# Kernel optimization log

Hardware: AMD Instinct MI355X
Metric: run time of the kernel (lower is better)

The kernel has to match this reference:

```python
"""Hybrid decoder trunk: DEPTH layers, each a Conformer-style macaron block whose token-mixing step
runs two mixers as parallel head groups (Hymba-style) on the same normalised input:
  group A: causal multi-scale pooling mixer (PoolFormer style; windows 2/4/8/16, cumulative-sum form)
  group B: multi-head latent attention (DeepSeek-V3 style; low-rank q and kv, decoupled rotary key)
Every sub-layer is pre-RMSNorm and adaLN-modulated (shift, scale, gate) by a per-sequence vector c.
Inputs:  x (BATCH, SEQ, D_MODEL) f32, c (BATCH, D_MODEL) f32, positions (BATCH, SEQ) int32, weights.
Output:  (BATCH, SEQ, D_MODEL).
"""
import math
import jax, jax.numpy as jnp
from jax import lax

D_MODEL = 1024
BATCH = 8
SEQ = 2048
DEPTH = 4

MIX_WIDTH = D_MODEL
POOL_WIDTH = MIX_WIDTH // 2
POOL_WINDOWS = (2, 4, 8, 16)
POOL_GROUPS = len(POOL_WINDOWS)
POOL_GC = POOL_WIDTH // POOL_GROUPS
N_HEADS = 4
QK_NOPE = 128
QK_ROPE = 64
V_HEAD = 128
QK_HEAD = QK_NOPE + QK_ROPE
MLA_WIDTH = N_HEADS * V_HEAD
Q_LORA = 384
KV_LORA = 256
ROPE_THETA = 10000.0
SOFTMAX_SCALE = 1.0 / math.sqrt(QK_HEAD)
Q_BLOCK = 128
IN_COLS = POOL_WIDTH + Q_LORA + KV_LORA + QK_ROPE
D_FF = 2816
N_SUBLAYERS = 3
EPS = 1e-6


def rms_norm(x, g):
    xf = x.astype(jnp.float32)
    y = xf * lax.rsqrt(jnp.mean(xf * xf, axis=-1, keepdims=True) + EPS)
    return (y * g.astype(jnp.float32)).astype(x.dtype)


def modulate(h, shift, scale):
    return h * (1 + scale[:, None, :]) + shift[:, None, :]


def swiglu(h, w_gate, w_up, w_down):
    return (jax.nn.silu(h @ w_gate) * (h @ w_up)) @ w_down


def rotate_half(x):
    x1, x2 = jnp.split(x, 2, axis=-1)
    return jnp.concatenate([-x2, x1], axis=-1)


def apply_rope(x, cos, sin):
    return x * cos + rotate_half(x) * sin


def causal_multiscale_pool(u, pool_w, pool_scale):
    B, S, C = u.shape
    cs = jnp.cumsum(u.astype(jnp.float32), axis=1)
    pos = jnp.arange(S)
    means = []
    for g, w in enumerate(POOL_WINDOWS):
        csg = cs[..., g * POOL_GC:(g + 1) * POOL_GC]
        lag = jnp.pad(csg, ((0, 0), (w, 0), (0, 0)))[:, :S]
        cnt = jnp.minimum(pos + 1, w).astype(jnp.float32)[None, :, None]
        means.append((csg - lag) / cnt)
    pooled = jnp.stack(means, axis=2).astype(u.dtype)
    diff = pooled - u.reshape(B, S, POOL_GROUPS, POOL_GC)
    y = jnp.einsum('bsgc,gcd->bsgd', diff, pool_w).reshape(B, S, C)
    return y * pool_scale


def mla_attention(cq, ckv, kr, q_a_norm, w_q_b, kv_a_norm, w_kv_b, cos, sin):
    B, S, _ = cq.shape
    q = (rms_norm(cq, q_a_norm) @ w_q_b).reshape(B, S, N_HEADS, QK_HEAD)
    q_nope, q_rope = q[..., :QK_NOPE], q[..., QK_NOPE:]
    q_rope = apply_rope(q_rope, cos[:, :, None, :], sin[:, :, None, :])
    kv = (rms_norm(ckv, kv_a_norm) @ w_kv_b).reshape(B, S, N_HEADS, QK_NOPE + V_HEAD)
    k_nope, v = kv[..., :QK_NOPE], kv[..., QK_NOPE:]
    k_rope = apply_rope(kr, cos, sin)

    nb = S // Q_BLOCK
    qn = q_nope.reshape(B, nb, Q_BLOCK, N_HEADS, QK_NOPE).transpose(1, 0, 3, 2, 4)
    qr = q_rope.reshape(B, nb, Q_BLOCK, N_HEADS, QK_ROPE).transpose(1, 0, 3, 2, 4)
    kn = k_nope.transpose(0, 2, 1, 3)
    vv = v.transpose(0, 2, 1, 3)
    kpos = jnp.arange(S)

    def block(args):
        qn_b, qr_b, i = args
        s = (jnp.einsum('bhqd,bhkd->bhqk', qn_b, kn)
             + jnp.einsum('bhqd,bkd->bhqk', qr_b, k_rope)).astype(jnp.float32) * SOFTMAX_SCALE
        qpos = i * Q_BLOCK + jnp.arange(Q_BLOCK)
        s = jnp.where(qpos[:, None] >= kpos[None, :], s, -jnp.inf)
        p = jax.nn.softmax(s, axis=-1).astype(vv.dtype)
        return jnp.einsum('bhqk,bhkd->bhqd', p, vv)

    o = lax.map(block, (qn, qr, jnp.arange(nb)))
    return o.transpose(1, 0, 3, 2, 4).reshape(B, S, MLA_WIDTH)


def setup_inputs(seed: int = 0) -> dict:
    key = jax.random.key(seed)
    ks = jax.random.split(key, 24)
    f32 = jnp.float32
    nrm = lambda k, shape, s: (jax.random.normal(k, shape, f32) * s)
    gain = lambda k, shape: 1.0 + 0.05 * jax.random.normal(k, shape, f32)
    D, F, L = D_MODEL, D_FF, DEPTH
    x = jax.random.normal(ks[0], (BATCH, SEQ, D), f32)
    c = jax.random.normal(ks[1], (BATCH, D), f32)
    positions = jnp.broadcast_to(jnp.arange(SEQ, dtype=jnp.int32)[None, :], (BATCH, SEQ))
    return {
        "x": x,
        "c": c,
        "positions": positions,
        "ada_w": nrm(ks[2], (L, D, 3 * N_SUBLAYERS * D), 0.5 * D ** -0.5),
        "ada_b": nrm(ks[3], (L, 3 * N_SUBLAYERS * D), 0.01),
        "ffn1_norm": gain(ks[4], (L, D)),
        "ffn1_w_gate": nrm(ks[5], (L, D, F), D ** -0.5),
        "ffn1_w_up": nrm(ks[6], (L, D, F), D ** -0.5),
        "ffn1_w_down": nrm(ks[7], (L, F, D), F ** -0.5),
        "mix_norm": gain(ks[8], (L, D)),
        "w_in": nrm(ks[9], (L, D, IN_COLS), D ** -0.5),
        "pool_w": nrm(ks[10], (L, POOL_GROUPS, POOL_GC, POOL_GC), POOL_GC ** -0.5),
        "pool_scale": gain(ks[11], (L, POOL_WIDTH)),
        "q_a_norm": gain(ks[12], (L, Q_LORA)),
        "w_q_b": nrm(ks[13], (L, Q_LORA, N_HEADS * QK_HEAD), Q_LORA ** -0.5),
        "kv_a_norm": gain(ks[14], (L, KV_LORA)),
        "w_kv_b": nrm(ks[15], (L, KV_LORA, N_HEADS * (QK_NOPE + V_HEAD)), KV_LORA ** -0.5),
        "w_out": nrm(ks[16], (L, MIX_WIDTH, D), MIX_WIDTH ** -0.5),
        "ffn2_norm": gain(ks[17], (L, D)),
        "ffn2_w_gate": nrm(ks[18], (L, D, F), D ** -0.5),
        "ffn2_w_up": nrm(ks[19], (L, D, F), D ** -0.5),
        "ffn2_w_down": nrm(ks[20], (L, F, D), F ** -0.5),
        "final_norm": gain(ks[21], (D,)),
    }


def reference(x, c, positions, ada_w, ada_b, ffn1_norm, ffn1_w_gate, ffn1_w_up, ffn1_w_down,
              mix_norm, w_in, pool_w, pool_scale, q_a_norm, w_q_b, kv_a_norm, w_kv_b, w_out,
              ffn2_norm, ffn2_w_gate, ffn2_w_up, ffn2_w_down, final_norm):
    inv_freq = 1.0 / (ROPE_THETA ** (jnp.arange(0, QK_ROPE, 2, dtype=jnp.float32) / QK_ROPE))
    ang = positions.astype(jnp.float32)[..., None] * inv_freq
    ang = jnp.concatenate([ang, ang], axis=-1)
    cos = jnp.cos(ang).astype(x.dtype)
    sin = jnp.sin(ang).astype(x.dtype)
    c_act = jax.nn.silu(c)

    for l in range(DEPTH):
        mod = c_act @ ada_w[l] + ada_b[l]
        (sh1, sc1, g1, sh2, sc2, g2, sh3, sc3, g3) = jnp.split(mod, 3 * N_SUBLAYERS, axis=-1)

        h = modulate(rms_norm(x, ffn1_norm[l]), sh1, sc1)
        x = x + 0.5 * g1[:, None, :] * swiglu(h, ffn1_w_gate[l], ffn1_w_up[l], ffn1_w_down[l])

        h = modulate(rms_norm(x, mix_norm[l]), sh2, sc2)
        z = h @ w_in[l]
        o1 = POOL_WIDTH
        o2 = o1 + Q_LORA
        o3 = o2 + KV_LORA
        y_pool = causal_multiscale_pool(z[..., :o1], pool_w[l], pool_scale[l])
        y_mla = mla_attention(z[..., o1:o2], z[..., o2:o3], z[..., o3:], q_a_norm[l], w_q_b[l],
                              kv_a_norm[l], w_kv_b[l], cos, sin)
        y = jnp.concatenate([y_pool, y_mla], axis=-1) @ w_out[l]
        x = x + g2[:, None, :] * y

        h = modulate(rms_norm(x, ffn2_norm[l]), sh3, sc3)
        x = x + 0.5 * g3[:, None, :] * swiglu(h, ffn2_w_gate[l], ffn2_w_up[l], ffn2_w_down[l])

    return rms_norm(x, final_norm)
```

## Files before the change

### kernel.hip

```cpp
#include <hip/hip_runtime.h>
#include <hip/hip_cooperative_groups.h>
#include <cstdio>
#include <cstdint>
namespace cg = cooperative_groups;

#ifndef MK_ONE_LAUNCH
#define MK_ONE_LAUNCH 1
#endif

#define LAS __attribute__((address_space(3)))
typedef unsigned short bf16_t;
typedef short bf16x8 __attribute__((ext_vector_type(8)));
typedef float f32x4 __attribute__((ext_vector_type(4)));
typedef float f32x2 __attribute__((ext_vector_type(2)));
typedef float f32x16 __attribute__((ext_vector_type(16)));
typedef unsigned u32x4 __attribute__((ext_vector_type(4)));
typedef unsigned u32x2 __attribute__((ext_vector_type(2)));
typedef __bf16 bf16x2_t __attribute__((ext_vector_type(2)));

constexpr int DM = 1024, NBATCH = 8, SEQ = 2048, TT = NBATCH * SEQ, DEPTH = 4, DFF = 2816;
constexpr int NINP = 1280;
constexpr int QLORA = 384, KVLORA = 256, NHEAD = 4, DQK = 192, DNOPE = 128, DROPE = 64, DVH = 128;
constexpr int MODW = 9 * DM;
constexpr float EPS = 1e-6f;
constexpr float QSCALE = 0.07216878364870322f * 1.4426950408889634f;

constexpr size_t MiB = 1u << 20;
constexpr size_t WL_BYTES = 40 * MiB;
constexpr size_t WO_GU1 = 0, WO_D1 = 11534336, WO_GU2 = 17301504, WO_D2 = 28835840, WO_IN = 34603008, WO_Q = 37224448, WO_K = 37814272,
                 WO_V = 38076416, WO_P = 38338560, WO_O = 38862848;
constexpr size_t WS_MOD = 160 * MiB, WS_COS = 162 * MiB, WS_SIN = 164 * MiB, WS_SSQ = 166 * MiB, WS_SSKV = 167 * MiB, WS_HN = 168 * MiB,
                 WS_ACT = 200 * MiB, WS_Z = 288 * MiB, WS_DIFF = 328 * MiB, WS_Q = 344 * MiB, WS_KN = 368 * MiB, WS_KR = 384 * MiB,
                 WS_VT = 386 * MiB, WS_Y = 402 * MiB, WS_END = 434 * MiB;

constexpr int NWAVES = 8, NTHREADS = 512;
constexpr int LDS_BYTES = 147456;

__device__ __forceinline__ unsigned cvtpk(float lo, float hi) { f32x2 v = {lo, hi}; bf16x2_t b = __builtin_convertvector(v, bf16x2_t); return __builtin_bit_cast(unsigned, b); }
__device__ __forceinline__ float bf2f(unsigned short h) { return __builtin_bit_cast(float, (unsigned)h << 16); }
__device__ __forceinline__ float wave_sum(float v) {
#pragma unroll
    for (int o = 1; o < 64; o <<= 1) v += __shfl_xor(v, o);
    return v;
}
__device__ __forceinline__ int lane_id_opaque() { int l; asm volatile("v_mbcnt_lo_u32_b32 %0, -1, 0\n\tv_mbcnt_hi_u32_b32 %0, -1, %0" : "=v"(l)); return l; }
__device__ __forceinline__ float silu_f(float x) { return x / (1.0f + __expf(-x)); }

namespace pg8 {
constexpr int BM = 256, BK = 64, HALF = 128, HTB = HALF * BK * 2, STAGE_BYTES = 8 * HTB, NXCD = 8, WGM = 8;
__host__ __device__ __forceinline__ int lds_byte(int r, int c) { const int st = (r >> 4) * 2 + (c >> 5), rr = r & 15, cc = c & 31, ob = rr * 64 + cc * 2; return st * 1024 + (ob ^ (((ob >> 9) & 1) << 5)); }
__host__ __device__ __forceinline__ void stage_rc(int b, int& R, int& C) { const int st = b / 1024, sb = b % 1024, swz = sb ^ (((sb >> 9) & 1) << 5); R = (st >> 1) * 16 + swz / 64; C = (st & 1) * 32 + (swz % 64) / 2; }
__host__ __device__ __forceinline__ int perm32(int rho) { const int n = rho >> 4, i = rho & 15; return 8 * (i >> 2) + 4 * n + (i & 3); }

struct Unit { int pm, pn; };
struct Gemm { const bf16_t* A; const bf16_t* Bt; int M, N, K, lda, ldb; };

struct StaticOrder {
    int nM, nN, nwg, G, c;
    __host__ __device__ void init(int M, int N, int G_, int c_) { nM = M / BM; nN = N / BM; nwg = nM * nN; G = G_; c = c_; }
    __host__ __device__ bool next(int i, Unit& u) const {
        const long L = (long)i * G + c; if (L >= nwg) return false;
        int wgid = (int)L; { const int q = nwg / NXCD, r = nwg % NXCD, xcd = wgid % NXCD, off = wgid / NXCD; wgid = (xcd < r ? xcd * (q + 1) : r * (q + 1) + (xcd - r) * q) + off; }
        const int nig = WGM * nN, gid = wgid / nig, fm = gid * WGM, gsz = (nM - fm) < WGM ? (nM - fm) : WGM;
        u.pm = fm + ((wgid % nig) % gsz); u.pn = (wgid % nig) / gsz; return true;
    }
};

template <class Epi, bool ALIGN_EPI>
__device__ __forceinline__ void gemm_phase(LAS unsigned char* lds, const Gemm g, const StaticOrder& S, const Epi& E, const int tid_l) {
    const int tid = tid_l, wid = __builtin_amdgcn_readfirstlane(tid >> 6), lane = tid & 63, wr = wid >> 2, wc = wid & 3, fr = lane & 15, fq = lane >> 4;
    const int K = g.K, nt = K / BK;
    unsigned voffA[2], voffB[2];
#pragma unroll
    for (int i = 0; i < 2; ++i) { int R, C; stage_rc(tid * 16 + i * 8192, R, C); const int Rb = Epi::PERM ? ((R & ~31) + perm32(R & 31)) : R;
        voffA[i] = (unsigned)(R * g.lda + C) * 2u; voffB[i] = (unsigned)(Rb * g.ldb + C) * 2u; }
    const size_t kstep = (size_t)(BK * 2);
    const size_t hstepA = (size_t)HALF * g.lda * 2, hstepB = (size_t)HALF * g.ldb * 2;
    const size_t tstepA = 2 * hstepA, tstepB = 2 * hstepB;
    const unsigned ldsw = (unsigned)wid * 1024u;
    const int aoff = lds_byte(wr * 64 + fr, fq * 8), boff = lds_byte(wc * 32 + fr, fq * 8);
#define PG8_SA(b, h) (((b) * 2 + (h)) * HTB)
#define PG8_SB(b, h) ((4 + (b) * 2 + (h)) * HTB)
#define PG8_STAGE(bufoff, gbase, voff) do { _Pragma("unroll") for (int _i = 0; _i < 2; ++_i) \
        __builtin_amdgcn_global_load_lds((const unsigned*)((const char*)(gbase) + (voff)[_i]), (LAS unsigned*)(lds + (bufoff) + ldsw + _i * 8192), 16, 0, 0); } while (0)
#define PG8_LDA(dst, b, h) do { _Pragma("unroll") for (int m = 0; m < 4; ++m) _Pragma("unroll") for (int k = 0; k < 2; ++k) dst[m][k] = *(const LAS bf16x8*)(lds + PG8_SA(b, h) + aoff + m * 2048 + k * 1024); } while (0)
#define PG8_LDB(dst, b, h) do { _Pragma("unroll") for (int n = 0; n < 2; ++n) _Pragma("unroll") for (int k = 0; k < 2; ++k) dst[n][k] = *(const LAS bf16x8*)(lds + PG8_SB(b, h) + boff + n * 2048 + k * 1024); } while (0)
#define PG8_MMA(ai, bj, At, Bt) do { __builtin_amdgcn_s_setprio(1); _Pragma("unroll") for (int m = 0; m < 4; ++m) _Pragma("unroll") for (int n = 0; n < 2; ++n) _Pragma("unroll") for (int k = 0; k < 2; ++k) \
        acc[ai][bj][m][n] = __builtin_amdgcn_mfma_f32_16x16x32_bf16(Bt[n][k], At[m][k], acc[ai][bj][m][n], 0, 0, 0); __builtin_amdgcn_s_setprio(0); } while (0)
#define PG8_WAIT_V(n) asm volatile("s_waitcnt vmcnt(" #n ")" ::: "memory")
#define PG8_WAIT_L(n) asm volatile("s_waitcnt lgkmcnt(" #n ")" ::: "memory")
#define PG8_BAR __builtin_amdgcn_s_barrier()
#define PG8_SCHED __builtin_amdgcn_sched_barrier(0)
    Unit cur, nxt; int ui = 0;
    if (!S.next(0, cur)) return;
    f32x4 acc[2][2][4][2];
#pragma unroll
    for (int a = 0; a < 2; ++a)
#pragma unroll
        for (int b = 0; b < 2; ++b)
#pragma unroll
            for (int m = 0; m < 4; ++m)
#pragma unroll
                for (int n = 0; n < 2; ++n) acc[a][b][m][n] = (f32x4){0.f, 0.f, 0.f, 0.f};
    bf16x8 At[4][2], B0[2][2], B1[2][2];
    const char* cA = (const char*)g.A + (size_t)cur.pm * tstepA; const char* cB = (const char*)g.Bt + (size_t)cur.pn * tstepB;
    PG8_STAGE(PG8_SB(0, 0), cB, voffB); PG8_STAGE(PG8_SB(0, 1), cB + hstepB, voffB); PG8_STAGE(PG8_SA(0, 0), cA, voffA); PG8_STAGE(PG8_SA(0, 1), cA + hstepA, voffA);
    if (wr == 1) PG8_BAR;
    PG8_WAIT_V(2); PG8_BAR;
    PG8_STAGE(PG8_SB(1, 0), cB + kstep, voffB); PG8_STAGE(PG8_SA(1, 0), cA + kstep, voffA); PG8_STAGE(PG8_SB(1, 1), cB + hstepB + kstep, voffB);
    PG8_WAIT_V(6); PG8_BAR;
    for (;;) {
        const bool has_next = S.next(ui + 1, nxt);
        const char* nA = has_next ? (const char*)g.A + (size_t)nxt.pm * tstepA : cA; const char* nB = has_next ? (const char*)g.Bt + (size_t)nxt.pn * tstepB : cB;
        for (int t = 0; t < nt; t += 2) {
            const bool last = (t == nt - 2);
            const char* a1 = cA + (size_t)(t + 1) * kstep;
// ... 230 lines not shown
    const unsigned kndst = ALDS_K + (tid >> 4) * AK_ROWB + (tid & 15) * 16, krdst = ALDS_K + (tid >> 3) * AK_ROWB + 256 + (tid & 7) * 16, vdst = ALDS_V + (tid >> 3) * AV_ROWB + (tid & 7) * 16;
    u32x4 kreg[6], vreg[4];
#define A_LOAD(j) do { _Pragma("unroll") for (int i = 0; i < 4; ++i) kreg[i] = *(const u32x4*)(knp + ((size_t)(j) * 128 + 64 * (i >> 1) + 32 * (i & 1)) * 512); \
                       _Pragma("unroll") for (int i = 0; i < 2; ++i) kreg[4 + i] = *(const u32x4*)(krp + ((size_t)(j) * 128 + 64 * i) * DROPE); \
                       _Pragma("unroll") for (int i = 0; i < 4; ++i) vreg[i] = *(const u32x4*)(vtp + (size_t)(64 * (i & 1)) * SEQ + (j) * 128 + 64 * (i >> 1)); } while (0)
#define A_STORE() do { _Pragma("unroll") for (int i = 0; i < 4; ++i) *(LAS u32x4*)(lds + kndst + (i >> 1) * AK_TILEB + 32 * (i & 1) * AK_ROWB) = kreg[i]; \
                       _Pragma("unroll") for (int i = 0; i < 2; ++i) *(LAS u32x4*)(lds + krdst + i * AK_TILEB) = kreg[4 + i]; \
                       _Pragma("unroll") for (int i = 0; i < 4; ++i) *(LAS u32x4*)(lds + vdst + (i >> 1) * AV_TILEB + 64 * (i & 1) * AV_ROWB) = vreg[i]; } while (0)
    A_LOAD(0); A_STORE(); __syncthreads();
    const LAS unsigned char* kt = lds + ALDS_K + g * AK_TILEB + ql * AK_ROWB + hi * 16;
    const LAS unsigned char* vtl = lds + ALDS_V + g * AV_TILEB + ql * AV_ROWB + hi * 8;
    for (int j = 0; j < nsteps; ++j) {
        if (j + 1 < nsteps) A_LOAD(j + 1);
        const int key0 = 64 * (2 * j + g);
        if (key0 <= q0 + 31) {
            f32x16 s0, s1;
#pragma unroll
            for (int r = 0; r < 16; ++r) { s0[r] = 0.f; s1[r] = 0.f; }
#pragma unroll
            for (int s = 0; s < 12; ++s) { const bf16x8 a0 = *(const LAS bf16x8*)(kt + s * 32), a1 = *(const LAS bf16x8*)(kt + 32 * AK_ROWB + s * 32), qv = *(const LAS bf16x8*)(qfl + s * 32);
                s0 = MFMA32(a0, qv, s0); s1 = MFMA32(a1, qv, s1); }
            if (key0 + 63 > q0) { const int qpos = q0 + ql;
#pragma unroll
                for (int r = 0; r < 16; ++r) { const int kk = key0 + crow(r, hi); if (kk > qpos) s0[r] = -INFINITY; if (kk + 32 > qpos) s1[r] = -INFINITY; } }
            float mx = fmaxf(s0[0], s1[0]);
#pragma unroll
            for (int r = 1; r < 16; ++r) mx = fmaxf(mx, fmaxf(s0[r], s1[r]));
            mx = fmaxf(mx, __shfl_xor(mx, 32));
            const float mn = fmaxf(mrun, mx), alpha = __builtin_amdgcn_exp2f(mrun - mn); mrun = mn;
            float ls = 0.f;
#pragma unroll
            for (int r = 0; r < 16; ++r) { s0[r] = __builtin_amdgcn_exp2f(s0[r] - mn); s1[r] = __builtin_amdgcn_exp2f(s1[r] - mn); ls += s0[r] + s1[r]; }
            lrun = lrun * alpha + ls;
#pragma unroll
            for (int d = 0; d < 4; ++d)
#pragma unroll
                for (int r = 0; r < 16; ++r) oT[d][r] *= alpha;
            bf16x8 pb[2][2];
#pragma unroll
            for (int sp = 0; sp < 2; ++sp) { u32x4 w0, w1;
                w0.x = cvtpk(s0[8 * sp + 0], s0[8 * sp + 1]); w0.y = cvtpk(s0[8 * sp + 2], s0[8 * sp + 3]); w0.z = cvtpk(s0[8 * sp + 4], s0[8 * sp + 5]); w0.w = cvtpk(s0[8 * sp + 6], s0[8 * sp + 7]);
                w1.x = cvtpk(s1[8 * sp + 0], s1[8 * sp + 1]); w1.y = cvtpk(s1[8 * sp + 2], s1[8 * sp + 3]); w1.z = cvtpk(s1[8 * sp + 4], s1[8 * sp + 5]); w1.w = cvtpk(s1[8 * sp + 6], s1[8 * sp + 7]);
                pb[0][sp] = __builtin_bit_cast(bf16x8, w0); pb[1][sp] = __builtin_bit_cast(bf16x8, w1); }
#pragma unroll
            for (int d = 0; d < 4; ++d)
#pragma unroll
                for (int kb = 0; kb < 2; ++kb)
#pragma unroll
                    for (int sp = 0; sp < 2; ++sp) { const LAS unsigned char* vp = vtl + d * 32 * AV_ROWB + (32 * kb + 16 * sp) * 2;
                        const u32x2 lo = *(const LAS u32x2*)vp, hh = *(const LAS u32x2*)(vp + 16);
                        u32x4 a; a.x = lo.x; a.y = lo.y; a.z = hh.x; a.w = hh.y;
                        oT[d] = MFMA32(__builtin_bit_cast(bf16x8, a), pb[kb][sp], oT[d]); }
        }
        __syncthreads();
        if (j + 1 < nsteps) A_STORE();
        __syncthreads();
    }
#undef A_LOAD
#undef A_STORE
    LAS float* mo = (LAS float*)lds;
    LAS float* ml = (LAS float*)(lds + 65536);
    if (g == 1) {
#pragma unroll
        for (int d = 0; d < 4; ++d)
#pragma unroll
            for (int r = 0; r < 16; ++r) mo[(rg * 64 + d * 16 + r) * 64 + lane] = oT[d][r];
        ml[(rg * 2 + 0) * 64 + lane] = mrun; ml[(rg * 2 + 1) * 64 + lane] = lrun;
    }
    __syncthreads();
    if (g == 0) {
        const float m1 = ml[(rg * 2 + 0) * 64 + lane], l1 = ml[(rg * 2 + 1) * 64 + lane];
        const float mn = fmaxf(mrun, m1), f0 = __builtin_amdgcn_exp2f(mrun - mn), f1 = __builtin_amdgcn_exp2f(m1 - mn);
        float lt = lrun * f0 + l1 * f1; lt += __shfl_xor(lt, 32);
        const float inv = 1.0f / lt, c0 = f0 * inv, c1 = f1 * inv;
        bf16_t* yp = Y + (tb + q0 + ql) * DM + 512 + h * DVH + 4 * hi;
#pragma unroll
        for (int d = 0; d < 4; ++d)
#pragma unroll
            for (int r4 = 0; r4 < 4; ++r4) { float o[4];
#pragma unroll
                for (int e = 0; e < 4; ++e) { const int r = 4 * r4 + e; o[e] = oT[d][r] * c0 + mo[(rg * 64 + d * 16 + r) * 64 + lane] * c1; }
                u32x2 w; w.x = cvtpk(o[0], o[1]); w.y = cvtpk(o[2], o[3]);
                *(u32x2*)(yp + 32 * d + 8 * r4) = w; }
    }
    __syncthreads();
}

struct Params {
    const float* x; const float* c; const int* pos; const float* ada_w; const float* ada_b;
    const float* ffn1_norm; const float* ffn1_wg; const float* ffn1_wu; const float* ffn1_wd;
    const float* mix_norm; const float* w_in; const float* pool_w; const float* pool_scale;
    const float* q_a_norm; const float* w_q_b; const float* kv_a_norm; const float* w_kv_b; const float* w_out;
    const float* ffn2_norm; const float* ffn2_wg; const float* ffn2_wu; const float* ffn2_wd; const float* final_norm;
    float* out; unsigned char* ws; int ph_lo, ph_hi;
};

struct ColMap { const float* p; };
template <class MapF>
__device__ __forceinline__ void conv_items(MapF mapf, int K, int Nout, int ldw, const float* gain, bf16_t* WT, LAS float* scr, int gw, int NGW, int lane, int& base) {
    const int nblk = Nout / 32, nitems = (K / 64) * nblk;
    int start = (gw - (base % NGW) + NGW) % NGW;
    for (int it = start; it < nitems; it += NGW) {
        const int kb = it / nblk, nb = it - kb * nblk, k0 = 64 * kb, n0 = 32 * nb;
        const float* src = mapf(n0 + (lane & 31));
#pragma unroll 8
        for (int i = 0; i < 32; ++i) { const int kk = 2 * i + (lane >> 5); float v = src ? src[(size_t)(k0 + kk) * ldw] : 0.f; if (gain) v *= gain[k0 + kk]; scr[kk * 33 + (lane & 31)] = v; }
        asm volatile("s_waitcnt lgkmcnt(0)" ::: "memory");
        const int c = lane & 7;
#pragma unroll
        for (int j = 0; j < 4; ++j) { const int n = (lane >> 3) + 8 * j; const LAS float* s = scr + (8 * c) * 33 + n;
            u32x4 o; o.x = cvtpk(s[0 * 33], s[1 * 33]); o.y = cvtpk(s[2 * 33], s[3 * 33]); o.z = cvtpk(s[4 * 33], s[5 * 33]); o.w = cvtpk(s[6 * 33], s[7 * 33]);
            *(u32x4*)(WT + (size_t)(n0 + n) * K + k0 + 8 * c) = o; }
        asm volatile("s_waitcnt lgkmcnt(0)" ::: "memory");
    }
    base += nitems;
}
__device__ __forceinline__ int rope_dim(int p) { const int g = p >> 5, rho = p & 31; return 16 * g + 4 * (rho >> 3) + (rho & 3) + 32 * ((rho >> 2) & 1); }

typedef const __attribute__((address_space(4))) struct Params* KArgsP;
__device__ __forceinline__ void prologue(KArgsP PP, LAS unsigned char* lds, const int tid_l) {
#define P (*PP)
    const int tid = tid_l, lane = tid & 63, wave = __builtin_amdgcn_readfirstlane(tid >> 6);
    const int G = gridDim.x, gw = blockIdx.x * NWAVES + wave, NGW = G * NWAVES;
    unsigned char* ws = P.ws;
    {
        LAS float* ca = (LAS float*)lds;
        LAS float* red = (LAS float*)(lds + 32768);
        for (int i = tid; i < NBATCH * DM; i += NTHREADS) ca[i] = silu_f(P.c[i]);
        __syncthreads();
        float* mod = (float*)(ws + WS_MOD);
        for (int it = blockIdx.x; it < DEPTH * (MODW / 64); it += G) {
            const int l = it / (MODW / 64), n0 = (it - l * (MODW / 64)) * 64;
            const float* W = P.ada_w + (size_t)l * DM * MODW + n0 + lane;
            float a[8];
#pragma unroll
            for (int b = 0; b < 8; ++b) a[b] = 0.f;
            const int kb0 = wave * 128;
#pragma unroll 8
            for (int k = 0; k < 128; ++k) { const float w = W[(size_t)(kb0 + k) * MODW];
#pragma unroll
                for (int b = 0; b < 8; ++b) a[b] += ca[b * DM + kb0 + k] * w; }
#pragma unroll
            for (int b = 0; b < 8; ++b) red[(wave * 8 + b) * 64 + lane] = a[b];
            __syncthreads();
            { float s = 0.f;
#pragma unroll
              for (int w = 0; w < 8; ++w) s += red[(w * 8 + wave) * 64 + lane];
              mod[((size_t)l * NBATCH + wave) * MODW + n0 + lane] = s + P.ada_b[(size_t)l * MODW + n0 + lane]; }
            __syncthreads();
        }
    }
    {
        float* cosT = (float*)(ws + WS_COS); float* sinT = (float*)(ws + WS_SIN);
        for (int i = blockIdx.x * NTHREADS + tid; i < TT * 32; i += G * NTHREADS) {
            const int t = i >> 5, d = i & 31;
            const float invf = 1.0f / powf(10000.0f, (float)(2 * d) * (1.0f / 64.0f));
            const float ang = (float)P.pos[t] * invf;
            const double rev = (double)ang * 0.15915494309189535; const float fr = (float)(rev - floor(rev));
            cosT[i] = __builtin_amdgcn_cosf(fr); sinT[i] = __builtin_amdgcn_sinf(fr);
        }
    }
    {
        LAS float* scr = (LAS float*)(lds + 65536 + wave * 8704);
        int base = 0;
        for (int l = 0; l < DEPTH; ++l) {
            unsigned char* wl = ws + (size_t)l * WL_BYTES;
// ... 7 lines not shown
            { const float* w = P.w_in + (size_t)l * DM * 1216;
              conv_items([=](int n) -> const float* { if (n < 1152) return w + n; if (n < 1216) return w + 1152 + rope_dim(n - 1152); return nullptr; },
                         DM, NINP, 1216, nullptr, (bf16_t*)(wl + WO_IN), scr, gw, NGW, lane, base); }
            { const float* w = P.w_q_b + (size_t)l * QLORA * 768;
              conv_items([=](int n) -> const float* { const int hd = n / DQK, wi = n - hd * DQK; return (wi < DNOPE) ? w + n : w + hd * DQK + DNOPE + rope_dim(wi - DNOPE); },
                         QLORA, 768, 768, P.q_a_norm + (size_t)l * QLORA, (bf16_t*)(wl + WO_Q), scr, gw, NGW, lane, base); }
            { const float* w = P.w_kv_b + (size_t)l * KVLORA * 1024;
              conv_items([=](int n) -> const float* { return w + (n >> 7) * 256 + (n & 127); }, KVLORA, 512, 1024, P.kv_a_norm + (size_t)l * KVLORA, (bf16_t*)(wl + WO_K), scr, gw, NGW, lane, base);
              conv_items([=](int n) -> const float* { return w + (n >> 7) * 256 + 128 + (n & 127); }, KVLORA, 512, 1024, P.kv_a_norm + (size_t)l * KVLORA, (bf16_t*)(wl + WO_V), scr, gw, NGW, lane, base); }
            { const float* w = P.w_out + (size_t)l * DM * DM;
              conv_items([=](int n) -> const float* { return w + n; }, DM, DM, DM, nullptr, (bf16_t*)(wl + WO_O), scr, gw, NGW, lane, base); }
            { const float* pw = P.pool_w + (size_t)l * 4 * 128 * 128; bf16_t* WT = (bf16_t*)(wl + WO_P);
              for (int i = blockIdx.x * NTHREADS + tid; i < 512 * 512 / 2; i += G * NTHREADS) { const int n = i >> 8, k = (i & 255) * 2;
                  float v0 = 0.f, v1 = 0.f; if ((k >> 7) == (n >> 7)) { const float* s = pw + (size_t)(n >> 7) * 16384 + (n & 127); v0 = s[(k & 127) * 128]; v1 = s[((k + 1) & 127) * 128]; }
                  ((unsigned*)WT)[i] = cvtpk(v0, v1); } }
        }
    }
}

#undef P
__device__ __forceinline__ void norm_phase(const float* xin, const float* w, const float* sh, const float* sc, bf16_t* hn, const int tid_l) {
    const int lane = tid_l & 63, wave = tid_l >> 6, gw = blockIdx.x * NWAVES + wave, NGW = gridDim.x * NWAVES;
    f32x4 wv[4];
#pragma unroll
    for (int j = 0; j < 4; ++j) wv[j] = *(const f32x4*)(w + 4 * lane + 256 * j);
    for (int row = gw; row < TT; row += NGW) {
        const int b = row / SEQ; const f32x4* xr = (const f32x4*)(xin + (size_t)row * DM) + lane;
        f32x4 v[4]; float s = 0.f;
#pragma unroll
        for (int j = 0; j < 4; ++j) { v[j] = xr[64 * j]; s += (v[j][0] * v[j][0] + v[j][1] * v[j][1]) + (v[j][2] * v[j][2] + v[j][3] * v[j][3]); }
        const float r = 1.0f / sqrtf(wave_sum(s) * (1.0f / DM) + EPS);
#pragma unroll
        for (int j = 0; j < 4; ++j) { const f32x4 scv = *(const f32x4*)(sc + (size_t)b * MODW + 4 * lane + 256 * j), shv = *(const f32x4*)(sh + (size_t)b * MODW + 4 * lane + 256 * j);
            const f32x4 o = v[j] * r * wv[j] * (scv + 1.0f) + shv;
            u32x2 pk; pk.x = cvtpk(o[0], o[1]); pk.y = cvtpk(o[2], o[3]);
            *(u32x2*)(hn + (size_t)row * DM + 4 * lane + 256 * j) = pk; }
    }
}
__device__ __forceinline__ void final_norm_phase(float* x, const float* w, const int tid_l) {
    const int lane = tid_l & 63, wave = tid_l >> 6, gw = blockIdx.x * NWAVES + wave, NGW = gridDim.x * NWAVES;
    f32x4 wv[4];
#pragma unroll
    for (int j = 0; j < 4; ++j) wv[j] = *(const f32x4*)(w + 4 * lane + 256 * j);
    for (int row = gw; row < TT; row += NGW) {
        f32x4* xr = (f32x4*)(x + (size_t)row * DM) + lane;
        f32x4 v[4]; float s = 0.f;
#pragma unroll
        for (int j = 0; j < 4; ++j) { v[j] = xr[64 * j]; s += (v[j][0] * v[j][0] + v[j][1] * v[j][1]) + (v[j][2] * v[j][2] + v[j][3] * v[j][3]); }
        const float r = 1.0f / sqrtf(wave_sum(s) * (1.0f / DM) + EPS);
#pragma unroll
        for (int j = 0; j < 4; ++j) xr[64 * j] = v[j] * r * wv[j];
    }
}
__device__ __forceinline__ void pooldiff_phase(const bf16_t* z, bf16_t* diff, const int tid_l) {
    for (int i = blockIdx.x * NTHREADS + tid_l; i < TT * 64; i += gridDim.x * NTHREADS) {
        const int t = i >> 6, c8 = (i & 63) * 8, grp = c8 >> 7, w = 2 << grp, s = t & (SEQ - 1);
        const int cnt = (s + 1 < w) ? s + 1 : w;
        float a[8];
#pragma unroll
        for (int e = 0; e < 8; ++e) a[e] = 0.f;
        u32x4 cur = *(const u32x4*)(z + (size_t)t * NINP + c8);
        for (int j = 0; j < cnt; ++j) { const u32x4 v = *(const u32x4*)(z + (size_t)(t - j) * NINP + c8);
#pragma unroll
            for (int e = 0; e < 4; ++e) { a[2 * e] += __builtin_bit_cast(float, v[e] << 16); a[2 * e + 1] += __builtin_bit_cast(float, v[e] & 0xffff0000u); } }
        const float inv = 1.0f / (float)cnt;
        u32x4 o;
#pragma unroll
        for (int e = 0; e < 4; ++e) { const float u0 = __builtin_bit_cast(float, cur[e] << 16), u1 = __builtin_bit_cast(float, cur[e] & 0xffff0000u);
            o[e] = cvtpk(a[2 * e] * inv - u0, a[2 * e + 1] * inv - u1); }
        *(u32x4*)(diff + (size_t)t * 512 + c8) = o;
    }
}

constexpr int PH_PER_LAYER = 11, N_PHASES = 1 + DEPTH * PH_PER_LAYER + 1;
typedef const __attribute__((address_space(4))) Params* KArgs;

__global__ void __launch_bounds__(NTHREADS, 2) fwd_kernel(Params Pbyval) {
    extern __shared__ __attribute__((aligned(16))) unsigned char lds_raw[];
    LAS unsigned char* lds = (LAS unsigned char*)lds_raw;
    cg::grid_group grid = cg::this_grid();
    KArgs pp0 = (KArgs)__builtin_amdgcn_kernarg_segment_ptr();
    const int ph_lo = pp0->ph_lo, ph_hi = pp0->ph_hi;
    const int wave_s = __builtin_amdgcn_readfirstlane(threadIdx.x >> 6);

    for (int ph = ph_lo; ph < ph_hi; ++ph) {
        KArgs pp = pp0; asm volatile("" : "+s"(pp));
        int wv_ = wave_s; asm volatile("" : "+s"(wv_)); int tid = (wv_ << 6) | lane_id_opaque();
        int G = gridDim.x, bx = blockIdx.x; asm volatile("" : "+s"(G), "+s"(bx));
        unsigned char* ws = pp->ws;
        if (ph == 0) { prologue(pp, lds, tid); }
        else if (ph == N_PHASES - 1) { final_norm_phase(pp->out, pp->final_norm, tid); }
        else {
#ifdef DBG_SP
            const int l = (ph - 1) / PH_PER_LAYER, sp = DBG_SP;
#else
            const int l = (ph - 1) / PH_PER_LAYER, sp = (ph - 1) % PH_PER_LAYER;
#endif
            const unsigned char* wl = ws + (size_t)l * WL_BYTES;
            const float* modl = (const float*)(ws + WS_MOD) + (size_t)l * NBATCH * MODW;
            pg8::StaticOrder S;
            switch (sp) {
            case 0: norm_phase((l == 0) ? pp->x : pp->out, pp->ffn1_norm + (size_t)l * DM, modl + 0 * DM, modl + 1 * DM, (bf16_t*)(ws + WS_HN), tid); break;
            case 1: { pg8::Gemm g{(const bf16_t*)(ws + WS_HN), (const bf16_t*)(wl + WO_GU1), TT, 2 * DFF, DM, DM, DM}; S.init(TT, 2 * DFF, G, bx); EpiSwiglu E{(bf16_t*)(ws + WS_ACT)};
                      pg8::gemm_phase<EpiSwiglu, true>(lds, g, S, E, tid); } break;
            case 2: { pg8::Gemm g{(const bf16_t*)(ws + WS_ACT), (const bf16_t*)(wl + WO_D1), TT, DM, DFF, DFF, DFF}; S.init(TT, DM, G, bx); EpiResid E{(l == 0) ? pp->x : pp->out, pp->out, modl + 2 * DM, 0.5f};
                      pg8::gemm_phase<EpiResid, false>(lds, g, S, E, tid); } break;
            case 3: norm_phase(pp->out, pp->mix_norm + (size_t)l * DM, modl + 3 * DM, modl + 4 * DM, (bf16_t*)(ws + WS_HN), tid); break;
            case 4: { pg8::Gemm g{(const bf16_t*)(ws + WS_HN), (const bf16_t*)(wl + WO_IN), TT, NINP, DM, DM, DM}; S.init(TT, NINP, G, bx);
                      EpiIn E{(bf16_t*)(ws + WS_Z), (float*)(ws + WS_SSQ), (float*)(ws + WS_SSKV), (bf16_t*)(ws + WS_KR), (const float*)(ws + WS_COS), (const float*)(ws + WS_SIN)};
                      pg8::gemm_phase<EpiIn, true>(lds, g, S, E, tid); } break;
            case 5: {
                const bf16_t* z = (const bf16_t*)(ws + WS_Z);
                LAS float* rst = (LAS float*)(lds + 131072);
                pg8::Unit u0;
#if !defined(DBG_SUB) || DBG_SUB==0
                pooldiff_phase(z, (bf16_t*)(ws + WS_DIFF), tid);
#endif
#if !defined(DBG_SUB) || DBG_SUB==1
                tid = (wv_ << 6) | lane_id_opaque();
                { pg8::Gemm g{z + 512, (const bf16_t*)(wl + WO_Q), TT, 768, QLORA, NINP, QLORA}; S.init(TT, 768, G, bx);
                  if (S.next(0, u0) && tid < 256) rst[tid] = row_rs12((const float*)(ws + WS_SSQ) + (size_t)(u0.pm * 256 + tid) * 12) * QSCALE;
                  __syncthreads();
                  EpiQ E{(bf16_t*)(ws + WS_Q), rst, (const float*)(ws + WS_COS), (const float*)(ws + WS_SIN)};
                  pg8::gemm_phase<EpiQ, false>(lds, g, S, E, tid); }
#endif
#if !defined(DBG_SUB) || DBG_SUB==2
                tid = (wv_ << 6) | lane_id_opaque();
                { pg8::Gemm g{z + 896, (const bf16_t*)(wl + WO_K), TT, 512, KVLORA, NINP, KVLORA}; S.init(TT, 512, G, (bx + 64) % G);
                  if (S.next(0, u0) && tid < 256) rst[tid] = row_rs8((const float*)(ws + WS_SSKV) + (size_t)(u0.pm * 256 + tid) * 8);
                  __syncthreads();
                  EpiK E{(bf16_t*)(ws + WS_KN), rst};
                  pg8::gemm_phase<EpiK, false>(lds, g, S, E, tid); }
#endif
#if !defined(DBG_SUB) || DBG_SUB==3
                tid = (wv_ << 6) | lane_id_opaque();
                { pg8::Gemm g{(const bf16_t*)(wl + WO_V), z + 896, 512, TT, KVLORA, KVLORA, NINP}; S.init(512, TT, G, (bx + 192) % G);
                  if (S.next(0, u0) && tid < 256) rst[tid] = row_rs8((const float*)(ws + WS_SSKV) + (size_t)(u0.pn * 256 + tid) * 8);
                  __syncthreads();
                  EpiVt E{(bf16_t*)(ws + WS_VT), rst};
                  pg8::gemm_phase<EpiVt, false>(lds, g, S, E, tid); }
#endif
            } break;
            case 6: {
#if !defined(DBG_SUB) || DBG_SUB==0
                for (int it = bx; it < 256; it += G) { const int bh = it >> 3, s = it & 7, b = bh >> 2, h = bh & 3;
                    attn_unit(lds, (const bf16_t*)(ws + WS_Q), (const bf16_t*)(ws + WS_KN), (const bf16_t*)(ws + WS_KR), (const bf16_t*)(ws + WS_VT), (bf16_t*)(ws + WS_Y), b, h, 15 - s, tid);
                    attn_unit(lds, (const bf16_t*)(ws + WS_Q), (const bf16_t*)(ws + WS_KN), (const bf16_t*)(ws + WS_KR), (const bf16_t*)(ws + WS_VT), (bf16_t*)(ws + WS_Y), b, h, s, tid); }
#endif
#if !defined(DBG_SUB) || DBG_SUB==1
                tid = (wv_ << 6) | lane_id_opaque();
                { pg8::Gemm g{(const bf16_t*)(ws + WS_DIFF), (const bf16_t*)(wl + WO_P), TT, 512, 512, 512, 512}; S.init(TT, 512, G, bx); EpiPool E{(bf16_t*)(ws + WS_Y), pp->pool_scale + (size_t)l * 512};
                  pg8::gemm_phase<EpiPool, false>(lds, g, S, E, tid); }
#endif
            } break;
            case 7: { pg8::Gemm g{(const bf16_t*)(ws + WS_Y), (const bf16_t*)(wl + WO_O), TT, DM, DM, DM, DM}; S.init(TT, DM, G, bx); EpiResid E{pp->out, pp->out, modl + 5 * DM, 1.0f};
                      pg8::gemm_phase<EpiResid, false>(lds, g, S, E, tid); } break;
            case 8: norm_phase(pp->out, pp->ffn2_norm + (size_t)l * DM, modl + 6 * DM, modl + 7 * DM, (bf16_t*)(ws + WS_HN), tid); break;
            case 9: { pg8::Gemm g{(const bf16_t*)(ws + WS_HN), (const bf16_t*)(wl + WO_GU2), TT, 2 * DFF, DM, DM, DM}; S.init(TT, 2 * DFF, G, bx); EpiSwiglu E{(bf16_t*)(ws + WS_ACT)};
                      pg8::gemm_phase<EpiSwiglu, true>(lds, g, S, E, tid); } break;
            case 10: { pg8::Gemm g{(const bf16_t*)(ws + WS_ACT), (const bf16_t*)(wl + WO_D2), TT, DM, DFF, DFF, DFF}; S.init(TT, DM, G, bx); EpiResid E{pp->out, pp->out, modl + 8 * DM, 0.5f};
                      pg8::gemm_phase<EpiResid, false>(lds, g, S, E, tid); } break;
            }
        }
        if (ph + 1 < ph_hi) grid.sync();
    }
}

extern "C" void kernel_launch(void* const* d_in, const int* in_sizes, int n_in, void* d_out, int out_size, void* d_ws, size_t ws_size, hipStream_t stream) {
    static int grid = 0;
    if (grid == 0) {
        if (n_in != 23 || out_size != TT * DM || ws_size < WS_END) { fprintf(stderr, "kernel_launch: unexpected problem (n_in %d, out %d, ws %zu)\n", n_in, out_size, ws_size); grid = -1; return; }
        int dev = 0, cus = 0, per_cu = 0;
        hipGetDevice(&dev); hipDeviceGetAttribute(&cus, hipDeviceAttributeMultiprocessorCount, dev);
        hipFuncSetAttribute((const void*)fwd_kernel, hipFuncAttributeMaxDynamicSharedMemorySize, LDS_BYTES);
        hipOccupancyMaxActiveBlocksPerMultiprocessor(&per_cu, (const void*)fwd_kernel, NTHREADS, LDS_BYTES);
        (void)hipGetLastError();
        if (per_cu < 1) { fprintf(stderr, "kernel_launch: occupancy query says %d blocks per CU\n", per_cu); per_cu = 1; }
        grid = cus;
    }
    if (grid < 0) return;
    Params p{};
    p.x = (const float*)d_in[0]; p.c = (const float*)d_in[1]; p.pos = (const int*)d_in[2]; p.ada_w = (const float*)d_in[3]; p.ada_b = (const float*)d_in[4];
    p.ffn1_norm = (const float*)d_in[5]; p.ffn1_wg = (const float*)d_in[6]; p.ffn1_wu = (const float*)d_in[7]; p.ffn1_wd = (const float*)d_in[8];
    p.mix_norm = (const float*)d_in[9]; p.w_in = (const float*)d_in[10]; p.pool_w = (const float*)d_in[11]; p.pool_scale = (const float*)d_in[12];
    p.q_a_norm = (const float*)d_in[13]; p.w_q_b = (const float*)d_in[14]; p.kv_a_norm = (const float*)d_in[15]; p.w_kv_b = (const float*)d_in[16]; p.w_out = (const float*)d_in[17];
    p.ffn2_norm = (const float*)d_in[18]; p.ffn2_wg = (const float*)d_in[19]; p.ffn2_wu = (const float*)d_in[20]; p.ffn2_wd = (const float*)d_in[21]; p.final_norm = (const float*)d_in[22];
    p.out = (float*)d_out; p.ws = (unsigned char*)d_ws;
#if MK_ONE_LAUNCH
    p.ph_lo = 0; p.ph_hi = N_PHASES;
    void* args[] = {&p};
    hipError_t e = hipLaunchCooperativeKernel((const void*)fwd_kernel, dim3(grid), dim3(NTHREADS), args, LDS_BYTES, stream);
    if (e != hipSuccess) fprintf(stderr, "cooperative launch failed: %s (grid %d)\n", hipGetErrorString(e), grid);
#else
    for (int ph = 0; ph < N_PHASES; ++ph) { p.ph_lo = ph; p.ph_hi = ph + 1;
        hipLaunchKernelGGL(fwd_kernel, dim3(grid), dim3(NTHREADS), LDS_BYTES, stream, p); }
#endif
}
```

Measured before the change: 5.100 ms.

## Replace cooperative grid sync with hierarchical per-XCD atomic barrier

Swaps cg grid.sync between phases (after the prologue) for a two-level barrier: blocks first arrive on a per-XCD counter, then one leader per XCD arrives on a top-level counter, and generation words release the waiters. The aim is to cut the cost of the roughly 45 grid-wide barriers by reducing contention on a single cross-die atomic. It adds a memset of the control words before each launch, spin loops with a timeout escape, and explicit acquire/release fences, so there is a risk of ordering or correctness bugs. It also adds an optional probe path that repeats phases, and recomputes tid at each use instead of holding it in a register.

```diff
diff --git a/kernel.hip b/kernel.hip
--- a/kernel.hip
+++ b/kernel.hip
@@ -31,7 +31,9 @@
                  WO_V = 38076416, WO_P = 38338560, WO_O = 38862848;
 constexpr size_t WS_MOD = 160 * MiB, WS_COS = 162 * MiB, WS_SIN = 164 * MiB, WS_SSQ = 166 * MiB, WS_SSKV = 167 * MiB, WS_HN = 168 * MiB,
                  WS_ACT = 200 * MiB, WS_Z = 288 * MiB, WS_DIFF = 328 * MiB, WS_Q = 344 * MiB, WS_KN = 368 * MiB, WS_KR = 384 * MiB,
-                 WS_VT = 386 * MiB, WS_Y = 402 * MiB, WS_END = 434 * MiB;
+                 WS_VT = 386 * MiB, WS_Y = 402 * MiB, WS_CTL = 434 * MiB, WS_END = 435 * MiB;
+constexpr size_t CTL_BYTES = 16384;
+constexpr int LDS_BARST = 147456 - 64;
 
 constexpr int NWAVES = 8, NTHREADS = 512;
 constexpr int LDS_BYTES = 147456;
@@ -428,6 +430,62 @@
                 for (int e = 0; e < 4; ++e) { const int r = 4 * r4 + e; o[e] = oT[d][r] * c0 + mo[(rg * 64 + d * 16 + r) * 64 + lane] * c1; }
                 u32x2 w; w.x = cvtpk(o[0], o[1]); w.y = cvtpk(o[2], o[3]);
                 *(u32x2*)(yp + 32 * d + 8 * r4) = w; }
+    }
+    __syncthreads();
+}
+
+
+#define XB_TMO      128
+#define XB_XCNT(j)  (256  + 64 * (j))
+#define XB_XSUB(j)  (1280 + 64 * (j))
+#define XB_XGEN(j)  (2304 + 64 * (j))
+#define XB_TOP      3328
+#define XB_TOPGEN   3392
+#define XCD_BAR_WORDS 3456
+#define XB_SPIN_CAP (1u << 22)
+__device__ __forceinline__ unsigned xb_ld(unsigned* p)              { return __hip_atomic_load(p, __ATOMIC_RELAXED, __HIP_MEMORY_SCOPE_AGENT); }
+__device__ __forceinline__ unsigned xb_add(unsigned* p, unsigned v) { return __hip_atomic_fetch_add(p, v, __ATOMIC_RELAXED, __HIP_MEMORY_SCOPE_AGENT); }
+__device__ __forceinline__ unsigned xb_xcc_id() { return (unsigned)__builtin_amdgcn_s_getreg((3 << 11) | 20) & 0xFu; }
+#define XB_SPIN(cond, bar) do { unsigned _sp = 0; while (cond) { __builtin_amdgcn_s_sleep(1); \
+    if ((++_sp & 255u) == 0u) { if (xb_ld(&(bar)[XB_TMO])) break; if (_sp > XB_SPIN_CAP) { atomicAdd(&(bar)[XB_TMO], 1u); break; } } } } while (0)
+__device__ __forceinline__ void xcd_barrier_complete(unsigned* bar, unsigned x, unsigned& nloc, unsigned& nx) {
+    const unsigned G = gridDim.x * gridDim.y * gridDim.z;
+    unsigned sum, cnt, mine, sp = 0u;
+    for (;;) {
+        sum = 0u; cnt = 0u; mine = 0u;
+#pragma unroll
+        for (unsigned j = 0; j < 16; ++j) { const unsigned c = xb_ld(&bar[XB_XCNT(j)]); sum += c; cnt += (c > 0u) ? 1u : 0u; mine = (j == x) ? c : mine; }
+        if (sum == G) break;
+        __builtin_amdgcn_s_sleep(1);
+        if ((++sp & 255u) == 0u) { if (xb_ld(&bar[XB_TMO])) break; if (sp > XB_SPIN_CAP) { atomicAdd(&bar[XB_TMO], 1u); break; } }
+    }
+    nloc = mine > 0u ? mine : 1u; nx = cnt > 0u ? cnt : 1u;
+}
+__device__ __forceinline__ void xcd_barrier(unsigned* bar, volatile LAS unsigned* st, bool leader) {
+    asm volatile("s_waitcnt vmcnt(0)" ::: "memory");
+    __syncthreads();
+    if (leader) {
+        const unsigned x = xb_xcc_id();
+        __builtin_amdgcn_s_waitcnt(0);
+        unsigned nloc = st[0], nx = st[1];
+        if (nloc == 0u) { xcd_barrier_complete(bar, x, nloc, nx); st[0] = nloc; st[1] = nx; }
+        const unsigned old = xb_add(&bar[XB_XSUB(x)], 1u);
+        const unsigned gen = old / nloc;
+        if (old + 1u == (gen + 1u) * nloc) {
+            __builtin_amdgcn_fence(__ATOMIC_RELEASE, "agent");
+            asm volatile("s_waitcnt vmcnt(0)" ::: "memory");
+            const unsigned og = xb_add(&bar[XB_TOP], 1u);
+            const unsigned tg = og / nx;
+            if (og + 1u == (tg + 1u) * nx) xb_add(&bar[XB_TOPGEN], 1u);
+            else XB_SPIN(xb_ld(&bar[XB_TOPGEN]) == tg, bar);
+            __builtin_amdgcn_fence(__ATOMIC_ACQUIRE, "agent");
+            xb_add(&bar[XB_XGEN(x)], 1u);
+            asm volatile("s_waitcnt vmcnt(0)" ::: "memory");
+        } else {
+            XB_SPIN(xb_ld(&bar[XB_XGEN(x)]) == gen, bar);
+            __builtin_amdgcn_fence(__ATOMIC_ACQUIRE, "agent");
+            asm volatile("s_waitcnt vmcnt(0)" ::: "memory");
+        }
     }
     __syncthreads();
 }
@@ -601,14 +659,24 @@
     KArgs pp0 = (KArgs)__builtin_amdgcn_kernarg_segment_ptr();
     const int ph_lo = pp0->ph_lo, ph_hi = pp0->ph_hi;
     const int wave_s = __builtin_amdgcn_readfirstlane(threadIdx.x >> 6);
+    volatile LAS unsigned* barst = (volatile LAS unsigned*)(lds + LDS_BARST);
+    if (threadIdx.x == 0) { barst[0] = 0u; barst[1] = 0u; (void)xb_add((unsigned*)(pp0->ws + WS_CTL) + XB_XCNT(xb_xcc_id()), 1u); }
+    __syncthreads();
 
     for (int ph = ph_lo; ph < ph_hi; ++ph) {
         KArgs pp = pp0; asm volatile("" : "+s"(pp));
-        int wv_ = wave_s; asm volatile("" : "+s"(wv_)); int tid = (wv_ << 6) | lane_id_opaque();
+        int wv_ = wave_s; asm volatile("" : "+s"(wv_));
+#define TIDN ((wv_ << 6) | lane_id_opaque())
         int G = gridDim.x, bx = blockIdx.x; asm volatile("" : "+s"(G), "+s"(bx));
         unsigned char* ws = pp->ws;
-        if (ph == 0) { prologue(pp, lds, tid); }
-        else if (ph == N_PHASES - 1) { final_norm_phase(pp->out, pp->final_norm, tid); }
+#ifdef PROBE_MASK
+        int nrep_ = 1;
+        if (ph == 0) { if (PROBE_MASK & (1 << 11)) nrep_ = 2; } else if (ph < N_PHASES - 1) { if (PROBE_MASK & (1 << ((ph - 1) % PH_PER_LAYER))) nrep_ = 2; }
+        for (int rep_ = 0; rep_ < nrep_; ++rep_) {
+        if (rep_) { __syncthreads(); grid.sync(); }
+#endif
+        if (ph == 0) { prologue(pp, lds, TIDN); }
+        else if (ph == N_PHASES - 1) { final_norm_phase(pp->out, pp->final_norm, TIDN); }
         else {
 #ifdef DBG_SP
             const int l = (ph - 1) / PH_PER_LAYER, sp = DBG_SP;
@@ -619,69 +687,69 @@
             const float* modl = (const float*)(ws + WS_MOD) + (size_t)l * NBATCH * MODW;
             pg8::StaticOrder S;
             switch (sp) {
-            case 0: norm_phase((l == 0) ? pp->x : pp->out, pp->ffn1_norm + (size_t)l * DM, modl + 0 * DM, modl + 1 * DM, (bf16_t*)(ws + WS_HN), tid); break;
+            case 0: norm_phase((l == 0) ? pp->x : pp->out, pp->ffn1_norm + (size_t)l * DM, modl + 0 * DM, modl + 1 * DM, (bf16_t*)(ws + WS_HN), TIDN); break;
             case 1: { pg8::Gemm g{(const bf16_t*)(ws + WS_HN), (const bf16_t*)(wl + WO_GU1), TT, 2 * DFF, DM, DM, DM}; S.init(TT, 2 * DFF, G, bx); EpiSwiglu E{(bf16_t*)(ws + WS_ACT)};
-                      pg8::gemm_phase<EpiSwiglu, true>(lds, g, S, E, tid); } break;
+                      pg8::gemm_phase<EpiSwiglu, true>(lds, g, S, E, TIDN); } break;
             case 2: { pg8::Gemm g{(const bf16_t*)(ws + WS_ACT), (const bf16_t*)(wl + WO_D1), TT, DM, DFF, DFF, DFF}; S.init(TT, DM, G, bx); EpiResid E{(l == 0) ? pp->x : pp->out, pp->out, modl + 2 * DM, 0.5f};
-                      pg8::gemm_phase<EpiResid, false>(lds, g, S, E, tid); } break;
-            case 3: norm_phase(pp->out, pp->mix_norm + (size_t)l * DM, modl + 3 * DM, modl + 4 * DM, (bf16_t*)(ws + WS_HN), tid); break;
+                      pg8::gemm_phase<EpiResid, false>(lds, g, S, E, TIDN); } break;
+            case 3: norm_phase(pp->out, pp->mix_norm + (size_t)l * DM, modl + 3 * DM, modl + 4 * DM, (bf16_t*)(ws + WS_HN), TIDN); break;
             case 4: { pg8::Gemm g{(const bf16_t*)(ws + WS_HN), (const bf16_t*)(wl + WO_IN), TT, NINP, DM, DM, DM}; S.init(TT, NINP, G, bx);
                       EpiIn E{(bf16_t*)(ws + WS_Z), (float*)(ws + WS_SSQ), (float*)(ws + WS_SSKV), (bf16_t*)(ws + WS_KR), (const float*)(ws + WS_COS), (const float*)(ws + WS_SIN)};
-                      pg8::gemm_phase<EpiIn, true>(lds, g, S, E, tid); } break;
+                      pg8::gemm_phase<EpiIn, true>(lds, g, S, E, TIDN); } break;
             case 5: {
                 const bf16_t* z = (const bf16_t*)(ws + WS_Z);
                 LAS float* rst = (LAS float*)(lds + 131072);
                 pg8::Unit u0;
 #if !defined(DBG_SUB) || DBG_SUB==0
-                pooldiff_phase(z, (bf16_t*)(ws + WS_DIFF), tid);
+                pooldiff_phase(z, (bf16_t*)(ws + WS_DIFF), TIDN);
 #endif
 #if !defined(DBG_SUB) || DBG_SUB==1
-                tid = (wv_ << 6) | lane_id_opaque();
-                { pg8::Gemm g{z + 512, (const bf16_t*)(wl + WO_Q), TT, 768, QLORA, NINP, QLORA}; S.init(TT, 768, G, bx);
-                  if (S.next(0, u0) && tid < 256) rst[tid] = row_rs12((const float*)(ws + WS_SSQ) + (size_t)(u0.pm * 256 + tid) * 12) * QSCALE;
+                                { pg8::Gemm g{z + 512, (const bf16_t*)(wl + WO_Q), TT, 768, QLORA, NINP, QLORA}; S.init(TT, 768, G, bx);
+                  { const int t_ = TIDN; if (S.next(0, u0) && t_ < 256) rst[t_] = row_rs12((const float*)(ws + WS_SSQ) + (size_t)(u0.pm * 256 + t_) * 12) * QSCALE; }
                   __syncthreads();
                   EpiQ E{(bf16_t*)(ws + WS_Q), rst, (const float*)(ws + WS_COS), (const float*)(ws + WS_SIN)};
-                  pg8::gemm_phase<EpiQ, false>(lds, g, S, E, tid); }
+                  pg8::gemm_phase<EpiQ, false>(lds, g, S, E, TIDN); }
 #endif
 #if !defined(DBG_SUB) || DBG_SUB==2
-                tid = (wv_ << 6) | lane_id_opaque();
-                { pg8::Gemm g{z + 896, (const bf16_t*)(wl + WO_K), TT, 512, KVLORA, NINP, KVLORA}; S.init(TT, 512, G, (bx + 64) % G);
-                  if (S.next(0, u0) && tid < 256) rst[tid] = row_rs8((const float*)(ws + WS_SSKV) + (size_t)(u0.pm * 256 + tid) * 8);
+                                { pg8::Gemm g{z + 896, (const bf16_t*)(wl + WO_K), TT, 512, KVLORA, NINP, KVLORA}; S.init(TT, 512, G, (bx + 64) % G);
+                  { const int t_ = TIDN; if (S.next(0, u0) && t_ < 256) rst[t_] = row_rs8((const float*)(ws + WS_SSKV) + (size_t)(u0.pm * 256 + t_) * 8); }
                   __syncthreads();
                   EpiK E{(bf16_t*)(ws + WS_KN), rst};
-                  pg8::gemm_phase<EpiK, false>(lds, g, S, E, tid); }
+                  pg8::gemm_phase<EpiK, false>(lds, g, S, E, TIDN); }
 #endif
 #if !defined(DBG_SUB) || DBG_SUB==3
-                tid = (wv_ << 6) | lane_id_opaque();
-                { pg8::Gemm g{(const bf16_t*)(wl + WO_V), z + 896, 512, TT, KVLORA, KVLORA, NINP}; S.init(512, TT, G, (bx + 192) % G);
-                  if (S.next(0, u0) && tid < 256) rst[tid] = row_rs8((const float*)(ws + WS_SSKV) + (size_t)(u0.pn * 256 + tid) * 8);
+                                { pg8::Gemm g{(const bf16_t*)(wl + WO_V), z + 896, 512, TT, KVLORA, KVLORA, NINP}; S.init(512, TT, G, (bx + 192) % G);
+                  { const int t_ = TIDN; if (S.next(0, u0) && t_ < 256) rst[t_] = row_rs8((const float*)(ws + WS_SSKV) + (size_t)(u0.pn * 256 + t_) * 8); }
                   __syncthreads();
                   EpiVt E{(bf16_t*)(ws + WS_VT), rst};
-                  pg8::gemm_phase<EpiVt, false>(lds, g, S, E, tid); }
+                  pg8::gemm_phase<EpiVt, false>(lds, g, S, E, TIDN); }
 #endif
             } break;
             case 6: {
 #if !defined(DBG_SUB) || DBG_SUB==0
                 for (int it = bx; it < 256; it += G) { const int bh = it >> 3, s = it & 7, b = bh >> 2, h = bh & 3;
-                    attn_unit(lds, (const bf16_t*)(ws + WS_Q), (const bf16_t*)(ws + WS_KN), (const bf16_t*)(ws + WS_KR), (const bf16_t*)(ws + WS_VT), (bf16_t*)(ws + WS_Y), b, h, 15 - s, tid);
-                    attn_unit(lds, (const bf16_t*)(ws + WS_Q), (const bf16_t*)(ws + WS_KN), (const bf16_t*)(ws + WS_KR), (const bf16_t*)(ws + WS_VT), (bf16_t*)(ws + WS_Y), b, h, s, tid); }
+                    attn_unit(lds, (const bf16_t*)(ws + WS_Q), (const bf16_t*)(ws + WS_KN), (const bf16_t*)(ws + WS_KR), (const bf16_t*)(ws + WS_VT), (bf16_t*)(ws + WS_Y), b, h, 15 - s, TIDN);
+                    attn_unit(lds, (const bf16_t*)(ws + WS_Q), (const bf16_t*)(ws + WS_KN), (const bf16_t*)(ws + WS_KR), (const bf16_t*)(ws + WS_VT), (bf16_t*)(ws + WS_Y), b, h, s, TIDN); }
 #endif
 #if !defined(DBG_SUB) || DBG_SUB==1
-                tid = (wv_ << 6) | lane_id_opaque();
-                { pg8::Gemm g{(const bf16_t*)(ws + WS_DIFF), (const bf16_t*)(wl + WO_P), TT, 512, 512, 512, 512}; S.init(TT, 512, G, bx); EpiPool E{(bf16_t*)(ws + WS_Y), pp->pool_scale + (size_t)l * 512};
-                  pg8::gemm_phase<EpiPool, false>(lds, g, S, E, tid); }
+                                { pg8::Gemm g{(const bf16_t*)(ws + WS_DIFF), (const bf16_t*)(wl + WO_P), TT, 512, 512, 512, 512}; S.init(TT, 512, G, bx); EpiPool E{(bf16_t*)(ws + WS_Y), pp->pool_scale + (size_t)l * 512};
+                  pg8::gemm_phase<EpiPool, false>(lds, g, S, E, TIDN); }
 #endif
             } break;
             case 7: { pg8::Gemm g{(const bf16_t*)(ws + WS_Y), (const bf16_t*)(wl + WO_O), TT, DM, DM, DM, DM}; S.init(TT, DM, G, bx); EpiResid E{pp->out, pp->out, modl + 5 * DM, 1.0f};
-                      pg8::gemm_phase<EpiResid, false>(lds, g, S, E, tid); } break;
-            case 8: norm_phase(pp->out, pp->ffn2_norm + (size_t)l * DM, modl + 6 * DM, modl + 7 * DM, (bf16_t*)(ws + WS_HN), tid); break;
+                      pg8::gemm_phase<EpiResid, false>(lds, g, S, E, TIDN); } break;
+            case 8: norm_phase(pp->out, pp->ffn2_norm + (size_t)l * DM, modl + 6 * DM, modl + 7 * DM, (bf16_t*)(ws + WS_HN), TIDN); break;
             case 9: { pg8::Gemm g{(const bf16_t*)(ws + WS_HN), (const bf16_t*)(wl + WO_GU2), TT, 2 * DFF, DM, DM, DM}; S.init(TT, 2 * DFF, G, bx); EpiSwiglu E{(bf16_t*)(ws + WS_ACT)};
-                      pg8::gemm_phase<EpiSwiglu, true>(lds, g, S, E, tid); } break;
+                      pg8::gemm_phase<EpiSwiglu, true>(lds, g, S, E, TIDN); } break;
             case 10: { pg8::Gemm g{(const bf16_t*)(ws + WS_ACT), (const bf16_t*)(wl + WO_D2), TT, DM, DFF, DFF, DFF}; S.init(TT, DM, G, bx); EpiResid E{pp->out, pp->out, modl + 8 * DM, 0.5f};
-                      pg8::gemm_phase<EpiResid, false>(lds, g, S, E, tid); } break;
+                      pg8::gemm_phase<EpiResid, false>(lds, g, S, E, TIDN); } break;
             }
         }
-        if (ph + 1 < ph_hi) grid.sync();
+#ifdef PROBE_MASK
+        }
+        if ((PROBE_MASK & (1 << 12)) && ph + 1 < ph_hi) grid.sync();
+#endif
+        if (ph + 1 < ph_hi) { if (ph == 0) grid.sync(); else xcd_barrier((unsigned*)(ws + WS_CTL), barst, (wv_ == 0) && (lane_id_opaque() == 0)); }
     }
 }
 
@@ -706,6 +774,7 @@
     p.ffn2_norm = (const float*)d_in[18]; p.ffn2_wg = (const float*)d_in[19]; p.ffn2_wu = (const float*)d_in[20]; p.ffn2_wd = (const float*)d_in[21]; p.final_norm = (const float*)d_in[22];
     p.out = (float*)d_out; p.ws = (unsigned char*)d_ws;
 #if MK_ONE_LAUNCH
+    if (hipMemsetAsync((char*)d_ws + WS_CTL, 0, CTL_BYTES, stream) != hipSuccess) { fprintf(stderr, "kernel_launch: memset of the barrier words failed\n"); return; }
     p.ph_lo = 0; p.ph_hi = N_PHASES;
     void* args[] = {&p};
     hipError_t e = hipLaunchCooperativeKernel((const void*)fwd_kernel, dim3(grid), dim3(NTHREADS), args, LDS_BYTES, stream);
```

Result: faster. 4.180 ms (-18.0%).
